# Kernel optimization log

Measured on AMD Instinct MI355X. Metric: run time of the kernel, lower is better.

## Reference

```python
import math
import jax
import jax.numpy as jnp
from jax import lax
import numpy as np

D_MODEL = 2048
BATCH = 1
SEQ = 16384
DEPTH = 4

MEM_LEN = 256
EPS = 1e-6
DN_HEADS = 8
DN_DK = 128
DN_DV = 128
DN_CONV = 4
DN_CHUNK = 64
SWA_HEADS = 8
SWA_KV_HEADS = 2
SWA_DH = 64
WINDOW = 128
SB_HEADS = 4
SB_DH = 128
SB_BLOCK = 128
X_HEADS = 4
X_DH = 128
D_FF = 4096
FFN_CONV = 3
N_BRANCH = 3

DN_QK_WIDTH = DN_HEADS * DN_DK
DN_WIDTH = DN_HEADS * DN_DV
SWA_WIDTH = SWA_HEADS * SWA_DH
SWA_KV_WIDTH = SWA_KV_HEADS * SWA_DH
SB_WIDTH = SB_HEADS * SB_DH
X_WIDTH = X_HEADS * X_DH
IN_SIZES = (2 * DN_QK_WIDTH + DN_WIDTH, DN_WIDTH, DN_HEADS, DN_HEADS, SWA_WIDTH, 2 * SWA_KV_WIDTH, 3 * SB_WIDTH, N_BRANCH * D_MODEL)
IN_COLS = sum(IN_SIZES)


def rmsnorm(x, g):
    xf = x.astype(jnp.float32)
    y = xf * lax.rsqrt(jnp.mean(xf * xf, axis=-1, keepdims=True) + EPS)
    return (y * g.astype(jnp.float32)).astype(x.dtype)


def l2norm(x):
    xf = x.astype(jnp.float32)
    return xf * lax.rsqrt(jnp.sum(xf * xf, axis=-1, keepdims=True) + EPS)


def causal_dwconv(x, w):
    width = w.shape[0]
    seq = x.shape[1]
    xp = jnp.pad(x, ((0, 0), (width - 1, 0), (0, 0)))
    out = xp[:, 0:seq] * w[0]
    for i in range(1, width):
        out = out + xp[:, i:i + seq] * w[i]
    return out


def split_cols(t, sizes):
    offsets = [int(o) for o in np.cumsum(sizes)[:-1]]
    return jnp.split(t, offsets, axis=-1)


def alibi_slopes(n):
    return jnp.exp2(-8.0 * (jnp.arange(n, dtype=jnp.float32) + 1.0) / n)


def gated_delta_rule(q, k, v, g, beta):
    bsz, seq, heads, dk = q.shape
    dv = v.shape[-1]
    c = DN_CHUNK
    n = seq // c
    f32 = jnp.float32

    def chunks(t):
        return t.astype(f32).reshape(bsz, n, c, heads, -1).transpose(0, 1, 3, 2, 4)

    qc = chunks(q) * (dk ** -0.5)
    kc = chunks(k)
    vc = chunks(v)
    gc = jnp.cumsum(g.astype(f32).reshape(bsz, n, c, heads).transpose(0, 1, 3, 2), axis=-1)
    bc = beta.astype(f32).reshape(bsz, n, c, heads).transpose(0, 1, 3, 2)[..., None]
    causal = jnp.tril(jnp.ones((c, c), dtype=bool))
    strict = jnp.tril(jnp.ones((c, c), dtype=bool), -1)
    diff = gc[..., :, None] - gc[..., None, :]
    decay = jnp.where(causal, jnp.exp(jnp.where(causal, diff, 0.0)), 0.0)
    kb = kc * bc
    kk = jnp.einsum('bnhid,bnhjd->bnhij', kb, kc) * decay
    t_mat = jnp.eye(c, dtype=f32) + jnp.where(strict, kk, 0.0)
    u = lax.linalg.triangular_solve(t_mat, vc * bc, left_side=True, lower=True, unit_diagonal=True)
    w = lax.linalg.triangular_solve(t_mat, kb * jnp.exp(gc)[..., None], left_side=True, lower=True, unit_diagonal=True)
    qk = jnp.einsum('bnhid,bnhjd->bnhij', qc, kc) * decay
    q_dec = qc * jnp.exp(gc)[..., None]
    k_dec = kc * jnp.exp(gc[..., -1:] - gc)[..., None]
    g_last = jnp.exp(gc[..., -1])

    def step(state, xs):
        qk_n, qd_n, kd_n, u_n, w_n, gl_n = xs
        v_new = u_n - jnp.einsum('bhcd,bhde->bhce', w_n, state)
        o = jnp.einsum('bhcd,bhde->bhce', qd_n, state) + jnp.einsum('bhij,bhje->bhie', qk_n, v_new)
        state = state * gl_n[..., None, None] + jnp.einsum('bhcd,bhce->bhde', kd_n, v_new)
        return state, o

    xs = tuple(jnp.moveaxis(t, 1, 0) for t in (qk, q_dec, k_dec, u, w, g_last))
    state0 = jnp.zeros((bsz, heads, dk, dv), f32)
    _, o = lax.scan(step, state0, xs)
    return o.transpose(1, 0, 3, 2, 4).reshape(bsz, seq, heads, dv)


def sliding_window_gqa(q, k, v, sinks):
    bsz, seq = q.shape[:2]
    n = seq // WINDOW
    grp = SWA_HEADS // SWA_KV_HEADS
    qb = q.reshape(bsz, n, WINDOW, SWA_KV_HEADS, grp, SWA_DH)

    def band(t):
        tb = t.reshape(bsz, n, WINDOW, SWA_KV_HEADS, SWA_DH)
        prev = jnp.pad(tb, ((0, 0), (1, 0), (0, 0), (0, 0), (0, 0)))[:, :-1]
        return jnp.concatenate([prev, tb], axis=2)

    kb = band(k)
    vb = band(v)
    s = jnp.einsum('bnqhgd,bnkhd->bnhgqk', qb, kb).astype(jnp.float32) * (SWA_DH ** -0.5)
    qi = jnp.arange(WINDOW)[:, None]
    kj = jnp.arange(2 * WINDOW)[None, :]
    dist = qi + WINDOW - kj
    blk = jnp.arange(n)[:, None, None]
    valid = (dist >= 0) & (dist < WINDOW) & (blk * WINDOW + kj - WINDOW >= 0)
    slopes = alibi_slopes(SWA_HEADS).reshape(SWA_KV_HEADS, grp)[:, :, None, None]
    s = s - slopes * dist.astype(jnp.float32)
    s = jnp.where(valid[None, :, None, None], s, -jnp.inf)
    sink = sinks.astype(jnp.float32).reshape(SWA_KV_HEADS, grp)[:, :, None, None]
    m = jnp.maximum(jnp.max(s, axis=-1, keepdims=True), sink)
    p = jnp.exp(s - m)
    p = p / (jnp.sum(p, axis=-1, keepdims=True) + jnp.exp(sink - m))
    o = jnp.einsum('bnhgqk,bnkhd->bnqhgd', p.astype(vb.dtype), vb)
    return o.reshape(bsz, seq, SWA_WIDTH)


def stick_breaking_attention(q, k, v):
    bsz, seq, heads, dh = q.shape
    n = seq // SB_BLOCK
    f32 = jnp.float32
    tri_incl = jnp.tril(jnp.ones((SB_BLOCK, SB_BLOCK), f32))
    tri_blocks = jnp.tril(jnp.ones((n, n), f32), -1)
    scale = dh ** -0.5
    outs = []
    for i in range(n):
        nk = i + 1
        length = nk * SB_BLOCK
        q_blk = q[:, i * SB_BLOCK:(i + 1) * SB_BLOCK]
        k_blk = k[:, :length]
        v_blk = v[:, :length]
        z = jnp.einsum('bqhd,bshd->bhqs', q_blk, k_blk).astype(f32) * scale
        qpos = i * SB_BLOCK + jnp.arange(SB_BLOCK)
        valid = jnp.arange(length)[None, :] < qpos[:, None]
        zm = jnp.where(valid, z, -jnp.inf)
        l = jax.nn.log_sigmoid(-zm).reshape(bsz, heads, SB_BLOCK, nk, SB_BLOCK)
        rev_in = jnp.einsum('bhqnj,js->bhqns', l, tri_incl)
        after = jnp.einsum('bhqm,mn->bhqn', jnp.sum(l, axis=-1), tri_blocks[:nk, :nk])
        rev = (rev_in + after[..., None]).reshape(bsz, heads, SB_BLOCK, length)
        a = jnp.exp(zm + rev)
        outs.append(jnp.einsum('bhqs,bshd->bqhd', a.astype(v.dtype), v_blk))
    o = jnp.concatenate(outs, axis=1)
    return o.reshape(bsz, seq, heads * dh)


def hybrid_mixer(xn, w_in, dn_conv, dn_a_log, dn_dt_bias, dn_norm, swa_sinks, w_br_dn, w_br_swa, w_br_sb, w_o):
    bsz, seq, _ = xn.shape
    proj = xn @ w_in
    dn_qkv, dn_z, dn_a, dn_b, swa_q, swa_kv, sb_qkv, gates = split_cols(proj, IN_SIZES)
    dn_qkv = jax.nn.silu(causal_dwconv(dn_qkv, dn_conv))
    q, k, v = split_cols(dn_qkv, (DN_QK_WIDTH, DN_QK_WIDTH, DN_WIDTH))
    q = l2norm(q.reshape(bsz, seq, DN_HEADS, DN_DK))
    k = l2norm(k.reshape(bsz, seq, DN_HEADS, DN_DK))
    v = v.reshape(bsz, seq, DN_HEADS, DN_DV)
    g = -jnp.exp(dn_a_log.astype(jnp.float32)) * jax.nn.softplus(dn_a.astype(jnp.float32) + dn_dt_bias.astype(jnp.float32))
    beta = jax.nn.sigmoid(dn_b.astype(jnp.float32))
    o_dn = gated_delta_rule(q, k, v, g, beta)
    o_dn = rmsnorm(o_dn, dn_norm) * jax.nn.silu(dn_z.reshape(bsz, seq, DN_HEADS, DN_DV).astype(jnp.float32))
    y_dn = o_dn.reshape(bsz, seq, DN_WIDTH).astype(xn.dtype)
    swa_k, swa_v = split_cols(swa_kv, (SWA_KV_WIDTH, SWA_KV_WIDTH))
    y_swa = sliding_window_gqa(swa_q.reshape(bsz, seq, SWA_HEADS, SWA_DH), swa_k.reshape(bsz, seq, SWA_KV_HEADS, SWA_DH), swa_v.reshape(bsz, seq, SWA_KV_HEADS, SWA_DH), swa_sinks)
    sb_q, sb_k, sb_v = split_cols(sb_qkv, (SB_WIDTH, SB_WIDTH, SB_WIDTH))
    y_sb = stick_breaking_attention(sb_q.reshape(bsz, seq, SB_HEADS, SB_DH), sb_k.reshape(bsz, seq, SB_HEADS, SB_DH), sb_v.reshape(bsz, seq, SB_HEADS, SB_DH))
    gate = jax.nn.sigmoid(gates).reshape(bsz, seq, N_BRANCH, D_MODEL)
    merged = gate[:, :, 0] * (y_dn @ w_br_dn) + gate[:, :, 1] * (y_swa @ w_br_swa) + gate[:, :, 2] * (y_sb @ w_br_sb)
    return merged @ w_o


def memory_cross_attention(hn, mem_n, w_xq, w_xkv, w_xo):
    bsz, seq, _ = hn.shape
    q = (hn @ w_xq).reshape(bsz, seq, X_HEADS, X_DH)
    kv = (mem_n @ w_xkv).reshape(bsz, mem_n.shape[1], 2, X_HEADS, X_DH)
    s = jnp.einsum('bqhd,bmhd->bhqm', q, kv[:, :, 0]).astype(jnp.float32) * (X_DH ** -0.5)
    p = jax.nn.softmax(s, axis=-1)
    o = jnp.einsum('bhqm,bmhd->bqhd', p.astype(kv.dtype), kv[:, :, 1])
    return o.reshape(bsz, seq, X_WIDTH) @ w_xo


def conv_ffn(hn, w_up, ffn_conv, w_down):
    up = causal_dwconv(hn @ w_up, ffn_conv)
    gate, val = jnp.split(up, 2, axis=-1)
    return (jax.nn.silu(gate) * val) @ w_down


def setup_inputs(seed: int = 0) -> dict:
    key = jax.random.key(seed)
    ks = jax.random.split(key, 24)
    f32 = jnp.float32

    def dense(k, shape, fan_in):
        return jax.random.normal(k, shape, f32) * (fan_in ** -0.5)

    def gain(k, shape):
        return 1.0 + 0.02 * jax.random.normal(k, shape, f32)

    dt = jnp.exp(jax.random.uniform(ks[6], (DEPTH, DN_HEADS), f32, minval=math.log(1e-3), maxval=math.log(0.1)))
    return {
        'x': jax.random.normal(ks[0], (BATCH, SEQ, D_MODEL), f32),
        'mem': jax.random.normal(ks[1], (BATCH, MEM_LEN, D_MODEL), f32),
        'norm_mix': gain(ks[2], (DEPTH, D_MODEL)),
        'w_in': dense(ks[3], (DEPTH, D_MODEL, IN_COLS), D_MODEL),
        'dn_conv': dense(ks[4], (DEPTH, DN_CONV, 2 * DN_QK_WIDTH + DN_WIDTH), DN_CONV),
        'dn_a_log': jnp.log(jax.random.uniform(ks[5], (DEPTH, DN_HEADS), f32, minval=1.0, maxval=16.0)),
        'dn_dt_bias': dt + jnp.log(-jnp.expm1(-dt)),
        'dn_norm': gain(ks[7], (DEPTH, DN_DV)),
        'swa_sinks': 0.5 * jax.random.normal(ks[8], (DEPTH, SWA_HEADS), f32),
        'w_br_dn': dense(ks[9], (DEPTH, DN_WIDTH, D_MODEL), DN_WIDTH),
        'w_br_swa': dense(ks[10], (DEPTH, SWA_WIDTH, D_MODEL), SWA_WIDTH),
        'w_br_sb': dense(ks[11], (DEPTH, SB_WIDTH, D_MODEL), SB_WIDTH),
        'w_o': dense(ks[12], (DEPTH, D_MODEL, D_MODEL), D_MODEL),
        'norm_xattn': gain(ks[13], (DEPTH, D_MODEL)),
        'norm_mem': gain(ks[14], (DEPTH, D_MODEL)),
        'w_xq': dense(ks[15], (DEPTH, D_MODEL, X_WIDTH), D_MODEL),
        'w_xkv': dense(ks[16], (DEPTH, D_MODEL, 2 * X_WIDTH), D_MODEL),
        'w_xo': dense(ks[17], (DEPTH, X_WIDTH, D_MODEL), X_WIDTH),
        'norm_ffn': gain(ks[18], (DEPTH, D_MODEL)),
        'w_up': dense(ks[19], (DEPTH, D_MODEL, 2 * D_FF), D_MODEL),
        'ffn_conv': dense(ks[20], (DEPTH, FFN_CONV, 2 * D_FF), FFN_CONV),
        'w_down': dense(ks[21], (DEPTH, D_FF, D_MODEL), D_FF),
        'norm_final': gain(ks[22], (D_MODEL,)),
# ... rest of the reference not shown
```

## Files before the change

### kernel.hip

```cpp
#include <hip/hip_runtime.h>
#include <cstdio>
#include <cstdint>

#define GAS __attribute__((address_space(1)))
#define LAS __attribute__((address_space(3)))
typedef unsigned short bf16;
typedef unsigned u32x4 __attribute__((ext_vector_type(4)));
typedef unsigned u32x2 __attribute__((ext_vector_type(2)));
typedef float f32x4 __attribute__((ext_vector_type(4)));
typedef float f32x2 __attribute__((ext_vector_type(2)));
typedef short bf16x8 __attribute__((ext_vector_type(8)));

constexpr int S_ = 16384, D_ = 2048, DEPTH_ = 4, MEML = 256, DFF = 4096;
constexpr int NPROJ = 12800;
constexpr int PC_DNQ = 0, PC_DNK = 1024, PC_DNV = 2048, PC_A = 3072, PC_B = 3080, PC_SBK = 3328, PC_GATE = 3840, PC_Z = 9984,
              PC_SWAQ = 11008, PC_SWAK = 11520, PC_SWAV = 11648, PC_SBQ = 11776, PC_SBV = 12288;
constexpr int NPART_A = 4096, NPART_B = NPROJ - NPART_A;
constexpr int IN_COLS_SRC = 12560;
constexpr float EPS_ = 1e-6f;

constexpr size_t MiB = 1u << 20;
constexpr size_t WS_CTL = 0, CTL_ZERO_BYTES = 1 * MiB;
constexpr size_t WS_WIN = 2 * MiB;
constexpr size_t WS_WUP = 202 * MiB;
// ... 5 lines not shown
constexpr size_t WS_WXQ = 458 * MiB;
constexpr size_t WS_WXKV = 466 * MiB;
constexpr size_t WS_WXO = 482 * MiB;
constexpr size_t WS_XN = 490 * MiB;
constexpr size_t WS_PROJ = 554 * MiB;
constexpr size_t WS_UP = 554 * MiB;
constexpr size_t WS_ACT = 810 * MiB;
constexpr size_t WS_DPREP = 954 * MiB;
constexpr size_t WS_ORAW = 1146 * MiB;
constexpr size_t WS_Y = 1210 * MiB;
constexpr size_t WS_MRG = 1274 * MiB;
constexpr size_t WS_MRGB = 1402 * MiB;
constexpr size_t WS_XQ = 1466 * MiB;
constexpr size_t WS_XO = 1482 * MiB;
constexpr size_t WS_KV = 1498 * MiB;
constexpr size_t WS_MEMN = 1500 * MiB;
constexpr size_t WS_GL = 1504 * MiB;
constexpr size_t WS_SSQ = 1506 * MiB, SSQ_BYTES = 2 * MiB;
constexpr size_t WS_OPB = 1508 * MiB;
constexpr size_t WS_END = 1540 * MiB;
constexpr int CW_BAR = 4096;
constexpr int CW_BAR2 = 8192;
constexpr int CW_B1CNT = 12288;
constexpr int CW_PREPCNT = 14336;
constexpr int CW_KMAX = 16384;

constexpr int RING_BYTES = 131072;
constexpr int LDSCTL_OFF = 162816, MISC_OFF = LDSCTL_OFF + 320;
constexpr int LDS_BYTES = 163840;
constexpr int NWAVES = 8;

#define LDS_WAIT() asm volatile("s_waitcnt lgkmcnt(0)" ::: "memory")
#define VM_WAIT() asm volatile("s_waitcnt vmcnt(0)" ::: "memory")
__device__ __forceinline__ unsigned cvt_pk_bf16(float lo, float hi) { unsigned r; asm volatile("v_cvt_pk_bf16_f32 %0, %1, %2" : "=v"(r) : "v"(lo), "v"(hi)); return r; }
__device__ __forceinline__ float bf_lo(unsigned w) { return __uint_as_float(w << 16); }
__device__ __forceinline__ float bf_hi(unsigned w) { return __uint_as_float(w & 0xffff0000u); }
__device__ __forceinline__ float bf2f(bf16 b) { return __uint_as_float(((unsigned)b) << 16); }
__device__ __forceinline__ float wave_sum(float v) {
#pragma unroll
    for (int o = 1; o < 64; o <<= 1) v += __shfl_xor(v, o);
    return v;
}
__device__ __forceinline__ float wave_max(float v) {
#pragma unroll
    for (int o = 1; o < 64; o <<= 1) v = fmaxf(v, __shfl_xor(v, o));
    return v;
}
// ... 347 lines not shown
    f32x4 gq[8];
#pragma unroll
    for (int j = 0; j < 8; ++j) gq[j] = gr[64 * j];
#pragma unroll
    for (int j = 0; j < 8; ++j) { const f32x4 gv = gq[j]; u32x2 w; w.x = cvt_pk_bf16(v[j].x * rstd * gv.x, v[j].y * rstd * gv.y); w.y = cvt_pk_bf16(v[j].z * rstd * gv.z, v[j].w * rstd * gv.w); o8[64 * j] = w; }
}
__device__ __forceinline__ void rms_row_f32_inplace(float* xrow, const float* g, int lane) {
    f32x4* xr = (f32x4*)xrow + lane; f32x4 v[8]; float s = 0.f;
#pragma unroll
    for (int j = 0; j < 8; ++j) { v[j] = xr[64 * j]; s += (v[j].x * v[j].x + v[j].y * v[j].y) + (v[j].z * v[j].z + v[j].w * v[j].w); }
    const float rstd = rsqrtf(wave_sum(s) * (1.f / D_) + EPS_);
    const f32x4* gr = (const f32x4*)g + lane;
#pragma unroll
    for (int j = 0; j < 8; ++j) { const f32x4 gv = gr[64 * j]; xr[64 * j] = v[j] * rstd * gv; }
}
__device__ __forceinline__ float red16(float v) { v += __shfl_xor(v, 1); v += __shfl_xor(v, 2); v += __shfl_xor(v, 4); v += __shfl_xor(v, 8); return v; }

typedef float f32x16 __attribute__((ext_vector_type(16)));
typedef __bf16 bf2v __attribute__((ext_vector_type(2)));
__device__ __forceinline__ unsigned pk2(float lo, float hi) { const f32x2 v = {lo, hi}; return __builtin_bit_cast(unsigned, __builtin_convertvector(v, bf2v)); }
#define MFMA16(a, b, c) __builtin_amdgcn_mfma_f32_16x16x32_bf16((a), (b), (c), 0, 0, 0)
#define MFMA32(a, b, c) __builtin_amdgcn_mfma_f32_32x32x16_bf16((a), (b), (c), 0, 0, 0)
constexpr int DU_NKW = 0, DU_QP = 32768, DU_BM = 49152, DU_OP = 81920, DU_BYTES = 98304;
constexpr int P_K = 0, P_Q = 17408, P_QD = 34816, P_VBT = 52224, P_KBGT = 70656, P_KDT = 89088, P_TINV = 107520, P_QK = 116736, P_T11T = 125952, P_M1T = 128512, P_SM = 131072, P_CW = 131584, P_PS = 137728;
constexpr int LDK = 136, LDT = 72, LDL = 68, LDS40 = 40;
__device__ __forceinline__ void st_dev8(unsigned char* p, u32x2 v) { __hip_atomic_store((unsigned long long*)p, __builtin_bit_cast(unsigned long long, v), __ATOMIC_RELAXED, __HIP_MEMORY_SCOPE_AGENT); }
__device__ __forceinline__ bf16x8 ldfrag(const LAS bf16* mat, int ld, int row0, int k0, int fr, int fq) { return *(const LAS bf16x8*)(mat + (row0 + fr) * ld + k0 + 8 * fq); }

__device__ __forceinline__ void delta_prep_unit(LAS unsigned char* lds, const bf16* proj, const float* convw  , float a_log, float dt_bias, unsigned char* dst  , float* gl_out, bf16* opb,
                                                int t0, int hd, int tid_in, unsigned* prev_cnt  ) {
    const int tid = launder_v(tid_in);
    const int lane = tid & 63, wave = __builtin_amdgcn_readfirstlane(tid >> 6), fr = lane & 15, fq = lane >> 4;
    LAS bf16* Kk = (LAS bf16*)(lds + P_K); LAS bf16* Qq = (LAS bf16*)(lds + P_Q); LAS bf16* QD = (LAS bf16*)(lds + P_QD);
    LAS bf16* VBT = (LAS bf16*)(lds + P_VBT); LAS bf16* KBGT = (LAS bf16*)(lds + P_KBGT); LAS bf16* KDT = (LAS bf16*)(lds + P_KDT);
    LAS bf16* TINV = (LAS bf16*)(lds + P_TINV); LAS bf16* QK = (LAS bf16*)(lds + P_QK); LAS bf16* T11T = (LAS bf16*)(lds + P_T11T); LAS bf16* M1T = (LAS bf16*)(lds + P_M1T);
    LAS float* Lf = (LAS float*)(lds + P_Q); LAS float* gcs = (LAS float*)(lds + P_SM); LAS float* bts = gcs + 64;
    const float scale = 0.08838834764831845f;
    __syncthreads();
    if (wave == 0) {
        const float a = bf2f(proj[(size_t)(t0 + lane) * NPROJ + PC_A + hd]), b = bf2f(proj[(size_t)(t0 + lane) * NPROJ + PC_B + hd]);
        float g = -__expf(a_log) * softplusf_(a + dt_bias);
#pragma unroll
        for (int off = 1; off < 64; off <<= 1) { const float nb = __shfl_up(g, off); if (lane >= off) g += nb; }
        gcs[lane] = g; bts[lane] = sigmoidf_(b);
        if (lane == 63) __hip_atomic_store(gl_out, __expf(g), __ATOMIC_RELAXED, __HIP_MEMORY_SCOPE_AGENT);
    }
    LAS bf16* RAW = (LAS bf16*)lds;
    const LAS float* CW = (const LAS float*)(lds + P_CW);
    {
        u32x4 rv[7];
#pragma unroll
        for (int q7 = 0; q7 < 7; ++q7) { const int ci = tid + 512 * q7, r = ci / 48, cc = ci % 48, sec = cc >> 4, c8 = cc & 15; const int tt = t0 - 3 + r;
            rv[q7] = (u32x4){0u, 0u, 0u, 0u};
            if (ci < 67 * 48 && tt >= 0) rv[q7] = *(const u32x4*)(proj + (size_t)tt * NPROJ + sec * 1024 + hd * 128 + 8 * c8); }
#pragma unroll
        for (int q7 = 0; q7 < 7; ++q7) { const int ci = tid + 512 * q7, r = ci / 48, cc = ci % 48; if (ci < 67 * 48) *(LAS u32x4*)(RAW + r * 392 + 8 * cc) = rv[q7]; }
    }
    asm volatile("s_waitcnt vmcnt(0)" ::: "memory");
    __syncthreads();
    if (prev_cnt && tid == 0) { __builtin_amdgcn_fence(__ATOMIC_RELEASE, "workgroup"); (void)xb_add(prev_cnt, 1u); }
    const int tok = lane, js = wave;
    LAS float* PS = (LAS float*)(lds + P_PS);
    float qv[16], kv[16], vv[16];
#pragma unroll
    for (int sec = 0; sec < 3; ++sec) {
        float acc[16];
#pragma unroll
        for (int i = 0; i < 16; ++i) acc[i] = 0.f;
#pragma unroll
        for (int tap = 0; tap < 4; ++tap) {
            const LAS bf16* rp = RAW + (tok + tap) * 392 + sec * 128 + 16 * js;
            const u32x4 r0 = *(const LAS u32x4*)rp, r1 = *(const LAS u32x4*)(rp + 8);
            const LAS float* wp = CW + tap * 384 + sec * 128 + 16 * js;
            const f32x4 w0 = *(const LAS f32x4*)(wp), w1 = *(const LAS f32x4*)(wp + 4), w2 = *(const LAS f32x4*)(wp + 8), w3 = *(const LAS f32x4*)(wp + 12);
            acc[0] += w0.x * bf_lo(r0.x); acc[1] += w0.y * bf_hi(r0.x); acc[2] += w0.z * bf_lo(r0.y); acc[3] += w0.w * bf_hi(r0.y);
            acc[4] += w1.x * bf_lo(r0.z); acc[5] += w1.y * bf_hi(r0.z); acc[6] += w1.z * bf_lo(r0.w); acc[7] += w1.w * bf_hi(r0.w);
            acc[8] += w2.x * bf_lo(r1.x); acc[9] += w2.y * bf_hi(r1.x); acc[10] += w2.z * bf_lo(r1.y); acc[11] += w2.w * bf_hi(r1.y);
            acc[12] += w3.x * bf_lo(r1.z); acc[13] += w3.y * bf_hi(r1.z); acc[14] += w3.z * bf_lo(r1.w); acc[15] += w3.w * bf_hi(r1.w);
        }
        float ss = 0.f;
#pragma unroll
        for (int i = 0; i < 16; ++i) { acc[i] = siluf_(acc[i]); ss += acc[i] * acc[i]; }
        if (sec < 2) PS[(sec * 8 + js) * 64 + tok] = ss;
// ... 47 lines not shown
    __syncthreads();
#pragma unroll
    for (int rep = 0; rep < 2; ++rep) {
        const int id = wave + 8 * rep, it = id >> 2, jt = id & 3;
        const int i = 16 * it + fr, j0 = 16 * jt + 4 * fq;
        f32x4 v = z4;
        if (it >= jt) {
            f32x4 acc = z4;
#pragma unroll
            for (int ks = 0; ks < 4; ++ks) acc = MFMA16(ldfrag(Kk, LDK, 16 * jt, 32 * ks, fr, fq), ldfrag(Kk, LDK, 16 * it, 32 * ks, fr, fq), acc);
            const float gi = gcs[i], bi = bts[i];
#pragma unroll
            for (int r = 0; r < 4; ++r) v[r] = (i > j0 + r) ? bi * acc[r] * __expf(gi - gcs[j0 + r]) : 0.f;
        }
        *(LAS f32x4*)(Lf + i * LDL + j0) = v;
        if ((it >= 2) != (jt >= 2)) { u32x2 o; o.x = pk2(v[0], v[1]); o.y = pk2(v[2], v[3]); *(LAS u32x2*)(TINV + i * LDT + j0) = o; }
    }
    __syncthreads();
    if (wave < 2) {
        const int off = 32 * wave, c = lane & 31;
        float A[32];
#pragma unroll
        for (int i = 0; i < 32; ++i) {
            const float lrow = Lf[(off + i) * LDL + off + c];
            float a0 = -lrow, a1 = 0.f;
#pragma unroll
            for (int j = 0; j < i; ++j) { const float s = __uint_as_float(__builtin_amdgcn_readlane(__float_as_uint(lrow), j)); if (j & 1) a1 -= s * A[j]; else a0 -= s * A[j]; }
            A[i] = a0 + a1;
        }
        if (lane < 32) {
#pragma unroll
            for (int j = 0; j < 32; ++j) TINV[(off + j) * LDT + off + c] = (bf16)(pk2(A[j] + (j == c ? 1.f : 0.f), 0.f) & 0xffffu);
            if (wave == 0) {
#pragma unroll
                for (int j = 0; j < 32; j += 2) *(LAS unsigned*)(T11T + c * LDS40 + j) = pk2(A[j] + (j == c ? 1.f : 0.f), A[j + 1] + (j + 1 == c ? 1.f : 0.f));
            }
        }
    }
    __syncthreads();
    if (wave < 4) {
        const int mt = wave >> 1, nt = wave & 1;
        const f32x4 acc = MFMA16(ldfrag(TINV, LDT, 32 + 16 * mt, 0, fr, fq), ldfrag(T11T, LDS40, 16 * nt, 0, fr, fq), z4);
        u32x2 o; o.x = pk2(acc[0], acc[1]); o.y = pk2(acc[2], acc[3]);
        *(LAS u32x2*)(M1T + (16 * nt + fr) * LDS40 + 16 * mt + 4 * fq) = o;
    }
    __syncthreads();
    if (wave < 4) {
// ... 5 lines not shown
    __syncthreads();
    {
        bf16x8 at[4][2];
#pragma unroll
        for (int mt = 0; mt < 4; ++mt)
#pragma unroll
            for (int ks = 0; ks < 2; ++ks) at[mt][ks] = ldfrag(TINV, LDT, 16 * mt, 32 * ks, fr, fq);
        bf16x8 bv[2], bk[2];
#pragma unroll
        for (int ks = 0; ks < 2; ++ks) { bv[ks] = ldfrag(VBT, LDT, 16 * wave, 32 * ks, fr, fq); bk[ks] = ldfrag(KBGT, LDT, 16 * wave, 32 * ks, fr, fq); }
        f32x4 au[4], aw[4];
#pragma unroll
        for (int mt = 0; mt < 4; ++mt) { au[mt] = z4; aw[mt] = z4;
#pragma unroll
            for (int ks = 0; ks < 2; ++ks) { au[mt] = MFMA16(at[mt][ks], bv[ks], au[mt]); aw[mt] = MFMA16(at[mt][ks], bk[ks], aw[mt]); } }
#pragma unroll
        for (int mt = 0; mt < 4; ++mt) {
            u32x2 o; o.x = pk2(au[mt][0], au[mt][1]); o.y = pk2(au[mt][2], au[mt][3]); *(LAS u32x2*)(VBT + (16 * wave + fr) * LDT + 16 * mt + 4 * fq) = o;
            o.x = pk2(aw[mt][0], aw[mt][1]); o.y = pk2(aw[mt][2], aw[mt][3]); *(LAS u32x2*)(KBGT + (16 * wave + fr) * LDT + 16 * mt + 4 * fq) = o;
        }
    }
    __syncthreads();
    LAS bf16* UT = VBT; LAS bf16* WT = KBGT;
    {
        bf16x8 kd[2];
#pragma unroll
        for (int ks = 0; ks < 2; ++ks) kd[ks] = ldfrag(KDT, LDT, 16 * wave, 32 * ks, fr, fq);
#pragma unroll 2
        for (int nt = 0; nt < 8; ++nt) {
            f32x4 an = z4, ab = z4;
#pragma unroll
            for (int ks = 0; ks < 2; ++ks) { an = MFMA16(ldfrag(WT, LDT, 16 * nt, 32 * ks, fr, fq), kd[ks], an); ab = MFMA16(kd[ks], ldfrag(UT, LDT, 16 * nt, 32 * ks, fr, fq), ab); }
            { const int m = 16 * wave + fr; u32x2 o; o.x = pk2(-an[0], -an[1]); o.y = pk2(-an[2], -an[3]);
              st_dev8(dst + DU_NKW + ((((m >> 5) * 8 + nt) * 64 + (m & 31) + 32 * (fq & 1)) * 16) + 8 * (fq >> 1), o); }
            { const int dv = 16 * nt + fr, d = 16 * wave + 4 * fq, rr = d & 31; u32x2 o; o.x = pk2(ab[0], ab[1]); o.y = pk2(ab[2], ab[3]);
              st_dev8(dst + DU_BM + (((((dv >> 5) * 4 + (d >> 5)) * 64 + (dv & 31) + 32 * ((rr >> 2) & 1)) * 16 + 4 * (rr >> 3)) * 2), o); }
        }
    }
    {
        bf16x8 wt[2], ut[2];
#pragma unroll
        for (int ks = 0; ks < 2; ++ks) { wt[ks] = ldfrag(WT, LDT, 16 * wave, 32 * ks, fr, fq); ut[ks] = ldfrag(UT, LDT, 16 * wave, 32 * ks, fr, fq); }
#pragma unroll 2
        for (int it = 0; it < 4; ++it) {
            f32x4 aq = z4, ao = z4;
#pragma unroll
            for (int ks = 0; ks < 2; ++ks) { const bf16x8 qf = ldfrag(QK, LDT, 16 * it, 32 * ks, fr, fq); aq = MFMA16(wt[ks], qf, aq); ao = MFMA16(ut[ks], qf, ao); }
            { const int i = 16 * it + fr; const u32x2 qd = *(const LAS u32x2*)(QD + i * LDK + 16 * wave + 4 * fq);
              u32x2 o; o.x = pk2(bf_lo(qd.x) - aq[0], bf_hi(qd.x) - aq[1]); o.y = pk2(bf_lo(qd.y) - aq[2], bf_hi(qd.y) - aq[3]);
              st_dev8(dst + DU_QP + ((((i >> 5) * 8 + wave) * 64 + (i & 31) + 32 * (fq & 1)) * 16) + 8 * (fq >> 1), o); }
            { u32x2 o; o.x = pk2(ao[0], ao[1]); o.y = pk2(ao[2], ao[3]); *(u32x2*)(opb + (size_t)(t0 + 16 * it + fr) * 1024 + hd * 128 + 16 * wave + 4 * fq) = o; }
        }
    }
}

__device__ __forceinline__ void delta_scan_head(LAS unsigned char* lds, const unsigned char* dprep  , const float* gl, bf16* oraw, int hd, int tid, unsigned* blk_cnt  , unsigned* tmo) {
    const int lane = tid & 63, wave = __builtin_amdgcn_readfirstlane(tid >> 6);
    constexpr int NCH = S_ / 64, SLOT = 49152, OBUF = 3 * SLOT;
    const unsigned char* ub = dprep + (size_t)hd * (S_ / 64) * DU_BYTES;
    constexpr size_t CSTEP = (size_t)DU_BYTES;
    volatile LAS unsigned* MISCW = (volatile LAS unsigned*)(lds + MISC_OFF);
    __syncthreads();
    const unsigned sv0 = MISCW[8], sv1 = MISCW[9], sv2 = MISCW[10], sv3 = MISCW[11];
#define SCAN_BLOCK_READY(b_) do { XB_SPIN(xb_ld(blk_cnt + (b_)) < 32u, tmo); __builtin_amdgcn_fence(__ATOMIC_ACQUIRE, "agent"); asm volatile("s_waitcnt vmcnt(0)" ::: "memory"); } while (0)
    if (tid == 0) SCAN_BLOCK_READY(0);
    __syncthreads();
#define SCAN_STAGE(n_, slot_) do { const unsigned char* src_ = ub + (size_t)(n_) * CSTEP + lane * 16; \
        _Pragma("unroll") for (int q_ = 0; q_ < 24; ++q_) { const int idx_ = (wave - 4) + 2 * q_; \
            __builtin_amdgcn_global_load_lds((const unsigned*)(src_ + idx_ * 1024), (LAS unsigned*)(lds + (slot_) * SLOT + idx_ * 1024), 16, 0, 0); } } while (0)
#define SCAN_FLUSH(n_) do { const int v_ = wave - 6; u32x4 t_[8]; \
        _Pragma("unroll") for (int i_ = 0; i_ < 8; ++i_) { const int tok_ = 32 * v_ + 4 * i_ + (lane >> 4), ck_ = (lane & 15) ^ (tok_ & 15); t_[i_] = *(const LAS u32x4*)(lds + OBUF + tok_ * 256 + ck_ * 16); } \
        _Pragma("unroll") for (int i_ = 0; i_ < 8; ++i_) { const int tok_ = 32 * v_ + 4 * i_ + (lane >> 4); *(u32x4*)(oraw + (size_t)(64 * (n_) + tok_) * 1024 + hd * 128 + 8 * (lane & 15)) = t_[i_]; } } while (0)
    if (wave >= 6) {
        __builtin_amdgcn_s_barrier(); asm volatile("" ::: "memory");
#pragma unroll 1
        for (int n = 0; n < NCH; ++n) {
            if (n > 0) SCAN_FLUSH(n - 1);
            asm volatile("s_waitcnt lgkmcnt(0)" ::: "memory");
            __builtin_amdgcn_s_barrier(); asm volatile("" ::: "memory");
            __builtin_amdgcn_s_barrier(); asm volatile("" ::: "memory");
        }
        SCAN_FLUSH(NCH - 1);
    } else if (wave >= 4) {
        SCAN_STAGE(0, 0); SCAN_STAGE(1, 1);
        asm volatile("s_waitcnt vmcnt(24)" ::: "memory");
        __builtin_amdgcn_s_barrier(); asm volatile("" ::: "memory");
#pragma unroll 1
        for (int n = 0; n < NCH; ++n) {
            if (((n + 3) & 31) == 0 && n + 3 < NCH) SCAN_BLOCK_READY((n + 3) >> 5);
            if (n + 2 < NCH) { SCAN_STAGE(n + 2, (n + 2) % 3); asm volatile("s_waitcnt vmcnt(24)" ::: "memory"); }
            else asm volatile("s_waitcnt vmcnt(0)" ::: "memory");
            __builtin_amdgcn_s_barrier(); asm volatile("" ::: "memory");
            __builtin_amdgcn_s_barrier(); asm volatile("" ::: "memory");
        }
    } else {
        f32x16 Sacc[4];
#pragma unroll
        for (int mt = 0; mt < 4; ++mt)
#pragma unroll
            for (int r = 0; r < 16; ++r) Sacc[mt][r] = 0.f;
        u32x4 bc[16];
        float gq2[2];
#pragma unroll
        for (int par = 0; par < 2; ++par) {
            const u32x4* bp = (const u32x4*)(ub + (size_t)par * CSTEP + DU_BM + (size_t)(wave * 4 * 64 + lane) * 32);
#pragma unroll
            for (int mt = 0; mt < 4; ++mt) { bc[8 * par + 2 * mt] = bp[mt * 128]; bc[8 * par + 2 * mt + 1] = bp[mt * 128 + 1]; }
            gq2[par] = gl[par * 8 + hd];
        }
        asm volatile("" ::: "memory");
        __builtin_amdgcn_s_barrier(); asm volatile("" ::: "memory");
#pragma unroll 1
// ... 44 lines not shown
#undef SCAN_FIDX
#undef SCAN_PACK
#undef SCAN_CINIT
#pragma unroll
            for (int f = 16; f < 48 - PD; ++f) { __builtin_amdgcn_sched_group_barrier(0x008, 1, 0); __builtin_amdgcn_sched_group_barrier(0x100, 1, 0); }
            __builtin_amdgcn_sched_group_barrier(0x008, PD, 0);
            asm volatile("s_waitcnt lgkmcnt(0)" ::: "memory");
            __builtin_amdgcn_s_barrier(); asm volatile("" ::: "memory");
#pragma unroll
            for (int mt = 0; mt < 2; ++mt) { const int tok = 32 * mt + (lane & 31);
#pragma unroll
                for (int gq = 0; gq < 4; ++gq) { u32x2 w; w.x = pk2(oacc[mt][4 * gq], oacc[mt][4 * gq + 1]); w.y = pk2(oacc[mt][4 * gq + 2], oacc[mt][4 * gq + 3]);
                    *(LAS u32x2*)(lds + OBUF + tok * 256 + (((4 * wave + gq) ^ (tok & 15)) * 16) + 8 * (lane >> 5)) = w; } }
            asm volatile("s_waitcnt lgkmcnt(0)" ::: "memory");
            __builtin_amdgcn_s_barrier(); asm volatile("" ::: "memory");
          }
        }
    }
    __syncthreads();
    if (tid == 0) { MISCW[8] = sv0; MISCW[9] = sv1; MISCW[10] = sv2; MISCW[11] = sv3; }
    __syncthreads();
#undef SCAN_STAGE
#undef SCAN_FLUSH
#undef SCAN_BLOCK_READY
}

__device__ __forceinline__ int vt_pos(int key) { const int kk = key & 15; return (key & ~15) + 8 * ((kk >> 2) & 1) + 4 * (kk >> 3) + (kk & 3); }
template <int DH, int NKEYS>
__device__ __forceinline__ void stage_k(LAS bf16* Kl, const bf16* __restrict__ src, int gld, int kbase, int tid, bool zero) {
    constexpr int CPR = DH / 8, NIT = NKEYS * CPR / 512;
    u32x4 v[NIT];
#pragma unroll
    for (int it = 0; it < NIT; ++it) { const int ci = tid + 512 * it, r = ci / CPR, c = ci % CPR; const unsigned z0 = (unsigned)launder_v(0); v[it] = (u32x4){z0, z0, z0, z0}; if (!zero) v[it] = *(const u32x4*)(src + (size_t)r * gld + 8 * c); }
#pragma unroll
    for (int it = 0; it < NIT; ++it) { const int ci = tid + 512 * it, r = ci / CPR, c = ci % CPR; *(LAS u32x4*)(Kl + (kbase + r) * (DH + 8) + 8 * c) = v[it]; }
}
template <int DH, int NKEYS>
__device__ __forceinline__ void stage_vt(LAS bf16* Vt, int ldv, const bf16* __restrict__ src, int gld, int kbase, int tid, bool zero) {
    constexpr int CPR = DH / 8, NIT = NKEYS * CPR / 512;
    u32x4 v[NIT];
#pragma unroll
    for (int it = 0; it < NIT; ++it) { const int ci = tid + 512 * it, r = ci % NKEYS, c = ci / NKEYS; const unsigned z0 = (unsigned)launder_v(0); v[it] = (u32x4){z0, z0, z0, z0}; if (!zero) v[it] = *(const u32x4*)(src + (size_t)r * gld + 8 * c); }
#pragma unroll
    for (int it = 0; it < NIT; ++it) { const int ci = tid + 512 * it, r = ci % NKEYS, c = ci / NKEYS;
        LAS bf16* d = Vt + (8 * c) * ldv + vt_pos(kbase + r); const u32x4 w = v[it];
        d[0] = (bf16)(w.x & 0xffffu); d[ldv] = (bf16)(w.x >> 16); d[2 * ldv] = (bf16)(w.y & 0xffffu); d[3 * ldv] = (bf16)(w.y >> 16);
        d[4 * ldv] = (bf16)(w.z & 0xffffu); d[5 * ldv] = (bf16)(w.z >> 16); d[6 * ldv] = (bf16)(w.w & 0xffffu); d[7 * ldv] = (bf16)(w.w >> 16); }
// ... 334 lines not shown
        CONVERT_WEIGHTS(0, -1, gw, NGW);
#pragma unroll 1
        for (int m = gw; m < S_; m += NGW) {
            const f32x4* xr = (const f32x4*)(AIN(0) + (size_t)m * D_) + lane; u32x2* o8 = (u32x2*)(XN + (size_t)m * D_) + lane; float ss = 0.f;
            f32x4 xv[8];
#pragma unroll
            for (int j = 0; j < 8; ++j) xv[j] = xr[64 * j];
#pragma unroll
            for (int j = 0; j < 8; ++j) { const f32x4 v = xv[j]; ss += (v.x * v.x + v.y * v.y) + (v.z * v.z + v.w * v.w); u32x2 w; w.x = cvt_pk_bf16(v.x, v.y); w.y = cvt_pk_bf16(v.z, v.w); o8[64 * j] = w; }
            ss = wave_sum(ss); if (lane == 0) SSQ[m] = (unsigned long long)(ss * 1048576.f); }
#pragma unroll 1
        for (int it = gw; it < 4 * MEML; it += NGW) { const int l = it / MEML, m = it % MEML;
            rms_row_bf16(AIN(1) + (size_t)m * D_, AIN(14) + l * D_, MEMN + ((size_t)l * MEML + m) * D_, lane); }
    }
    GRID_BAR();

#pragma unroll 1
    for (int l = 0; l < DEPTH_; ++l) {

        { WS_PTRS(); pg8::Gemm g{XN, Win_t + (size_t)l * NPROJ * D_, S_, NPART_A, D_, D_, D_}; pg8::StaticOrder SO; SO.init(S_, NPART_A, G, bx);
          pg8::EpiProj E{PROJ, NPROJ, SSQ + (size_t)(3 * l) * S_, GATES, PC_GATE, NPART_A};
          pg8::gemm_phase<pg8::EpiProj, pg8::StaticOrder, true>(lds, g, SO, E); }
        GRID_BAR();
        { PHASE_IDS();
        if (bx < 8) delta_scan_head(lds, DPREP, GL, ORAW, bx, tid, ctl + CW_PREPCNT + l * 64 + bx * 8, ctl + CW_BAR);
        else {
            { float kmax = 0.f;
#pragma unroll 1
              for (int t = gw - 8 * NWAVES; t < S_; t += NGW - 8 * NWAVES) { const u32x4 r = *(const u32x4*)(PROJ + (size_t)t * NPROJ + PC_SBK + 8 * lane); float ss = dot8(r, r); ss = red16(ss); kmax = fmaxf(kmax, ss); }
              if ((lane & 15) == 0) atomicMax(ctl + CW_KMAX + l * 64 + (lane >> 4), __float_as_uint(kmax));
              const float* convw = AIN(4) + (size_t)l * 4 * 3072; const float* alog = AIN(5) + l * 8; const float* dtb = AIN(6) + l * 8;
              int cur_hd = -1; unsigned* prevc = nullptr;
              const int j = bx - 8, NSH = G - 8, nfull = ((S_ / 64) * 8 / NSH) * NSH, nrem = (S_ / 64) * 8 - nfull, jx = (NSH == 248) ? j - 184 : j;
#pragma unroll 1
              for (int k = 0; k < (S_ / 64) * 8 / NSH + 1; ++k) {
                int u = j + k * NSH;
                if (u >= nfull) { if (jx < 0 || jx >= nrem) break; u = nfull + jx; }
                const int hd = u & 7;
                if (hd != cur_hd) {
                    __syncthreads();
                    for (int i = tid; i < 4 * 384; i += NWAVES * 64) { const int tap = i / 384, c = i % 384; ((LAS float*)(lds + P_CW))[i] = convw[tap * 3072 + (c >> 7) * 1024 + hd * 128 + (c & 127)]; }
                    cur_hd = hd; }
                delta_prep_unit(lds, PROJ, convw, alog[hd], dtb[hd], DPREP + ((size_t)hd * (S_ / 64) + (u >> 3)) * DU_BYTES, GL + u, OPB, (u >> 3) * 64, hd, tid, prevc);
                prevc = ctl + CW_PREPCNT + l * 64 + hd * 8 + (u >> 8); }
              asm volatile("s_waitcnt vmcnt(0)" ::: "memory");
              __syncthreads();
              if (prevc && tid == 0) { __builtin_amdgcn_fence(__ATOMIC_RELEASE, "workgroup"); (void)xb_add(prevc, 1u); }
              __syncthreads(); }
            const int late = (bx >> 3) & 1;
            if (late) { CONVERT_WEIGHTS(-1, l, gw - 8 * NWAVES, NGW - 8 * NWAVES); __syncthreads(); }
            { pg8::Gemm g{XN, Win_t + (size_t)l * NPROJ * D_ + (size_t)PC_SWAQ * D_, S_, NPROJ - PC_SWAQ, D_, D_, D_}; pg8::StaticOrder SO; SO.init(S_, NPROJ - PC_SWAQ, G - 8, bx - 8);
              pg8::EpiBf16 E{PROJ + PC_SWAQ, NPROJ, SSQ + (size_t)(3 * l) * S_};
              pg8::gemm_phase<pg8::EpiBf16, pg8::StaticOrder, true>(lds, g, SO, E); }
            asm volatile("s_waitcnt vmcnt(0)" ::: "memory");
            __syncthreads();
            if (tid == 0) { __builtin_amdgcn_fence(__ATOMIC_RELEASE, "agent"); asm volatile("s_waitcnt vmcnt(0)" ::: "memory"); (void)xb_add(ctl + CW_B1CNT + l * 64, 1u); }
            { const int cB = (bx - 8 + 56) % (G - 8);
              pg8::Gemm g{XN, Win_t + (size_t)l * NPROJ * D_ + (size_t)NPART_A * D_, S_, PC_SWAQ - NPART_A, D_, D_, D_}; pg8::StaticOrder SO; SO.init(S_, PC_SWAQ - NPART_A, G - 8, cB);
              pg8::EpiProj E{PROJ + NPART_A, NPROJ, SSQ + (size_t)(3 * l) * S_, GATES + (NPART_A - PC_GATE), 0, PC_GATE + 6144 - NPART_A};
              pg8::gemm_phase<pg8::EpiProj, pg8::StaticOrder, true>(lds, g, SO, E); }
            if (tid == 0) { unsigned* bar0 = ctl + CW_BAR; XB_SPIN(xb_ld(ctl + CW_B1CNT + l * 64) < (unsigned)(G - 8), bar0); __builtin_amdgcn_fence(__ATOMIC_ACQUIRE, "agent"); asm volatile("s_waitcnt vmcnt(0)" ::: "memory"); }
            __syncthreads();
            {
              const int j = bx - 8, NSH = G - 8;
              const float* sinks = AIN(8) + l * 8;
              int u0, u1, u2;
              if (NSH == 248) {
                  const bool shortg = (j >= 184 && j < 192) || j >= 200;
                  if (shortg) { const int si = j < 192 ? j - 184 : 8 + (j - 200); u0 = 2 * si; u1 = 2 * si + 1; u2 = 256 + si; }
                  else { const int li = j < 184 ? j : j - 8;
                      if (li < 144) { u0 = 112 + li; u1 = 256 + 56 + li; u2 = -1; }
// ... 91 lines not shown
```

Measured before the change: 9.496 ms.

## Move delta prep to its own grid phase with async LDS prefetch

The gated-DeltaNet chunk prep no longer overlaps with the scan through per-block ready counters. It now runs as its own phase across all workgroups, followed by a grid barrier before the scan. The next chunk's raw projection rows and a/b gate values are prefetched straight into LDS with global_load_lds while the current chunk's final MFMAs run, and the agent-scope atomic stores become plain stores. This removes counter spinning and per-unit load latency, but adds a full grid barrier and gives up the overlap of prep with the scan and the SWA/SB projection GEMMs.

Measured after the change: 9.464 ms. Within noise of the previous version (-0.3%).

```diff
diff --git a/kernel.hip b/kernel.hip
--- a/kernel.hip
+++ b/kernel.hip
@@ -51,7 +51,7 @@
 constexpr int CW_BAR = 4096;
 constexpr int CW_BAR2 = 8192;
 constexpr int CW_B1CNT = 12288;
-constexpr int CW_PREPCNT = 14336;
+constexpr int CW_ZERO16 = 200000;
 constexpr int CW_KMAX = 16384;
 
 constexpr int RING_BYTES = 131072;
@@ -445,13 +445,26 @@
 #define MFMA16(a, b, c) __builtin_amdgcn_mfma_f32_16x16x32_bf16((a), (b), (c), 0, 0, 0)
 #define MFMA32(a, b, c) __builtin_amdgcn_mfma_f32_32x32x16_bf16((a), (b), (c), 0, 0, 0)
 constexpr int DU_NKW = 0, DU_QP = 32768, DU_BM = 49152, DU_OP = 81920, DU_BYTES = 98304;
-constexpr int P_K = 0, P_Q = 17408, P_QD = 34816, P_VBT = 52224, P_KBGT = 70656, P_KDT = 89088, P_TINV = 107520, P_QK = 116736, P_T11T = 125952, P_M1T = 128512, P_SM = 131072, P_CW = 131584, P_PS = 137728;
+constexpr int P_K = 0, P_Q = 17408, P_VBT = 52736, P_KBGT = 71168, P_KDT = 89600, P_TINV = 108032, P_QK = 117248, P_T11T = 126464, P_M1T = 129024, P_SM = 131584, P_CW = 132096, P_PS = 138240, P_QD = 142336, P_AB = 159744;
 constexpr int LDK = 136, LDT = 72, LDL = 68, LDS40 = 40;
-__device__ __forceinline__ void st_dev8(unsigned char* p, u32x2 v) { __hip_atomic_store((unsigned long long*)p, __builtin_bit_cast(unsigned long long, v), __ATOMIC_RELAXED, __HIP_MEMORY_SCOPE_AGENT); }
 __device__ __forceinline__ bf16x8 ldfrag(const LAS bf16* mat, int ld, int row0, int k0, int fr, int fq) { return *(const LAS bf16x8*)(mat + (row0 + fr) * ld + k0 + 8 * fq); }
 
+__device__ __forceinline__ void prep_stage_raw(LAS unsigned char* lds, const bf16* proj, const unsigned char* zero16, int t0, int hd, int tid) {
+    const int lane = tid & 63, wave = __builtin_amdgcn_readfirstlane(tid >> 6);
+#pragma unroll
+    for (int q = 0; q < 7; ++q) {
+        const int grp = wave + 8 * q, i = grp * 64 + lane, r = i / 49, c = i % 49, tt = t0 - 3 + r;
+        const unsigned char* src = (c < 48 && tt >= 0) ? (const unsigned char*)(proj + (size_t)tt * NPROJ + (c >> 4) * 1024 + hd * 128 + 8 * (c & 15)) : zero16;
+        if (i < 67 * 49) __builtin_amdgcn_global_load_lds((const unsigned*)src, (LAS unsigned*)(lds + grp * 1024), 16, 0, 0);
+    }
+    if (wave == 0) {
+        const bf16* ap = proj + (size_t)(t0 + lane) * NPROJ + (hd & ~1);
+        __builtin_amdgcn_global_load_lds((const unsigned*)(ap + PC_A), (LAS unsigned*)(lds + P_AB), 4, 0, 0);
+        __builtin_amdgcn_global_load_lds((const unsigned*)(ap + PC_B), (LAS unsigned*)(lds + P_AB + 256), 4, 0, 0);
+    }
+}
 __device__ __forceinline__ void delta_prep_unit(LAS unsigned char* lds, const bf16* proj, const float* convw  , float a_log, float dt_bias, unsigned char* dst  , float* gl_out, bf16* opb,
-                                                int t0, int hd, int tid_in, unsigned* prev_cnt  ) {
+                                                int t0, int hd, int tid_in, const unsigned char* zero16, int next_t0) {
     const int tid = launder_v(tid_in);
     const int lane = tid & 63, wave = __builtin_amdgcn_readfirstlane(tid >> 6), fr = lane & 15, fq = lane >> 4;
     LAS bf16* Kk = (LAS bf16*)(lds + P_K); LAS bf16* Qq = (LAS bf16*)(lds + P_Q); LAS bf16* QD = (LAS bf16*)(lds + P_QD);
@@ -459,29 +472,20 @@
     LAS bf16* TINV = (LAS bf16*)(lds + P_TINV); LAS bf16* QK = (LAS bf16*)(lds + P_QK); LAS bf16* T11T = (LAS bf16*)(lds + P_T11T); LAS bf16* M1T = (LAS bf16*)(lds + P_M1T);
     LAS float* Lf = (LAS float*)(lds + P_Q); LAS float* gcs = (LAS float*)(lds + P_SM); LAS float* bts = gcs + 64;
     const float scale = 0.08838834764831845f;
-    __syncthreads();
+    asm volatile("s_waitcnt lgkmcnt(0)" ::: "memory"); __builtin_amdgcn_s_barrier(); asm volatile("" ::: "memory");
+    asm volatile("s_waitcnt vmcnt(16)" ::: "memory");
     if (wave == 0) {
-        const float a = bf2f(proj[(size_t)(t0 + lane) * NPROJ + PC_A + hd]), b = bf2f(proj[(size_t)(t0 + lane) * NPROJ + PC_B + hd]);
+        const unsigned aw = *(const LAS unsigned*)(lds + P_AB + lane * 4), bw = *(const LAS unsigned*)(lds + P_AB + 256 + lane * 4);
+        const float a = (hd & 1) ? bf_hi(aw) : bf_lo(aw), b = (hd & 1) ? bf_hi(bw) : bf_lo(bw);
         float g = -__expf(a_log) * softplusf_(a + dt_bias);
 #pragma unroll
         for (int off = 1; off < 64; off <<= 1) { const float nb = __shfl_up(g, off); if (lane >= off) g += nb; }
         gcs[lane] = g; bts[lane] = sigmoidf_(b);
-        if (lane == 63) __hip_atomic_store(gl_out, __expf(g), __ATOMIC_RELAXED, __HIP_MEMORY_SCOPE_AGENT);
-    }
+        if (lane == 63) *gl_out = __expf(g);
+    }
+    asm volatile("s_waitcnt lgkmcnt(0)" ::: "memory"); __builtin_amdgcn_s_barrier(); asm volatile("" ::: "memory");
     LAS bf16* RAW = (LAS bf16*)lds;
     const LAS float* CW = (const LAS float*)(lds + P_CW);
-    {
-        u32x4 rv[7];
-#pragma unroll
-        for (int q7 = 0; q7 < 7; ++q7) { const int ci = tid + 512 * q7, r = ci / 48, cc = ci % 48, sec = cc >> 4, c8 = cc & 15; const int tt = t0 - 3 + r;
-            rv[q7] = (u32x4){0u, 0u, 0u, 0u};
-            if (ci < 67 * 48 && tt >= 0) rv[q7] = *(const u32x4*)(proj + (size_t)tt * NPROJ + sec * 1024 + hd * 128 + 8 * c8); }
-#pragma unroll
-        for (int q7 = 0; q7 < 7; ++q7) { const int ci = tid + 512 * q7, r = ci / 48, cc = ci % 48; if (ci < 67 * 48) *(LAS u32x4*)(RAW + r * 392 + 8 * cc) = rv[q7]; }
-    }
-    asm volatile("s_waitcnt vmcnt(0)" ::: "memory");
-    __syncthreads();
-    if (prev_cnt && tid == 0) { __builtin_amdgcn_fence(__ATOMIC_RELEASE, "workgroup"); (void)xb_add(prev_cnt, 1u); }
     const int tok = lane, js = wave;
     LAS float* PS = (LAS float*)(lds + P_PS);
     float qv[16], kv[16], vv[16];
@@ -575,7 +579,8 @@
         float A[32];
 #pragma unroll
         for (int i = 0; i < 32; ++i) {
-            const float lrow = Lf[(off + i) * LDL + off + c];
+            float lrow = Lf[(off + i) * LDL + off + c];
+            if (i > 0) asm volatile("" : "+v"(lrow) : "v"(A[i - 1]));
             float a0 = -lrow, a1 = 0.f;
 #pragma unroll
             for (int j = 0; j < i; ++j) { const float s = __uint_as_float(__builtin_amdgcn_readlane(__float_as_uint(lrow), j)); if (j & 1) a1 -= s * A[j]; else a0 -= s * A[j]; }
@@ -627,6 +632,10 @@
     }
     __syncthreads();
     LAS bf16* UT = VBT; LAS bf16* WT = KBGT;
+    if (next_t0 >= 0) {
+        prep_stage_raw(lds, proj, zero16, next_t0, hd, tid);
+    }
+    asm volatile("" ::: "memory"); __builtin_amdgcn_sched_barrier(0);
     {
         bf16x8 kd[2];
 #pragma unroll
@@ -637,9 +646,9 @@
 #pragma unroll
             for (int ks = 0; ks < 2; ++ks) { an = MFMA16(ldfrag(WT, LDT, 16 * nt, 32 * ks, fr, fq), kd[ks], an); ab = MFMA16(kd[ks], ldfrag(UT, LDT, 16 * nt, 32 * ks, fr, fq), ab); }
             { const int m = 16 * wave + fr; u32x2 o; o.x = pk2(-an[0], -an[1]); o.y = pk2(-an[2], -an[3]);
-              st_dev8(dst + DU_NKW + ((((m >> 5) * 8 + nt) * 64 + (m & 31) + 32 * (fq & 1)) * 16) + 8 * (fq >> 1), o); }
+              *(u32x2*)(dst + DU_NKW + ((((m >> 5) * 8 + nt) * 64 + (m & 31) + 32 * (fq & 1)) * 16) + 8 * (fq >> 1)) = o; }
             { const int dv = 16 * nt + fr, d = 16 * wave + 4 * fq, rr = d & 31; u32x2 o; o.x = pk2(ab[0], ab[1]); o.y = pk2(ab[2], ab[3]);
-              st_dev8(dst + DU_BM + (((((dv >> 5) * 4 + (d >> 5)) * 64 + (dv & 31) + 32 * ((rr >> 2) & 1)) * 16 + 4 * (rr >> 3)) * 2), o); }
+              *(u32x2*)(dst + DU_BM + (((((dv >> 5) * 4 + (d >> 5)) * 64 + (dv & 31) + 32 * ((rr >> 2) & 1)) * 16 + 4 * (rr >> 3)) * 2)) = o; }
         }
     }
     {
@@ -653,13 +662,13 @@
             for (int ks = 0; ks < 2; ++ks) { const bf16x8 qf = ldfrag(QK, LDT, 16 * it, 32 * ks, fr, fq); aq = MFMA16(wt[ks], qf, aq); ao = MFMA16(ut[ks], qf, ao); }
             { const int i = 16 * it + fr; const u32x2 qd = *(const LAS u32x2*)(QD + i * LDK + 16 * wave + 4 * fq);
               u32x2 o; o.x = pk2(bf_lo(qd.x) - aq[0], bf_hi(qd.x) - aq[1]); o.y = pk2(bf_lo(qd.y) - aq[2], bf_hi(qd.y) - aq[3]);
-              st_dev8(dst + DU_QP + ((((i >> 5) * 8 + wave) * 64 + (i & 31) + 32 * (fq & 1)) * 16) + 8 * (fq >> 1), o); }
+              *(u32x2*)(dst + DU_QP + ((((i >> 5) * 8 + wave) * 64 + (i & 31) + 32 * (fq & 1)) * 16) + 8 * (fq >> 1)) = o; }
             { u32x2 o; o.x = pk2(ao[0], ao[1]); o.y = pk2(ao[2], ao[3]); *(u32x2*)(opb + (size_t)(t0 + 16 * it + fr) * 1024 + hd * 128 + 16 * wave + 4 * fq) = o; }
         }
     }
 }
 
-__device__ __forceinline__ void delta_scan_head(LAS unsigned char* lds, const unsigned char* dprep  , const float* gl, bf16* oraw, int hd, int tid, unsigned* blk_cnt  , unsigned* tmo) {
+__device__ __forceinline__ void delta_scan_head(LAS unsigned char* lds, const unsigned char* dprep  , const float* gl, bf16* oraw, int hd, int tid) {
     const int lane = tid & 63, wave = __builtin_amdgcn_readfirstlane(tid >> 6);
     constexpr int NCH = S_ / 64, SLOT = 49152, OBUF = 3 * SLOT;
     const unsigned char* ub = dprep + (size_t)hd * (S_ / 64) * DU_BYTES;
@@ -667,8 +676,6 @@
     volatile LAS unsigned* MISCW = (volatile LAS unsigned*)(lds + MISC_OFF);
     __syncthreads();
     const unsigned sv0 = MISCW[8], sv1 = MISCW[9], sv2 = MISCW[10], sv3 = MISCW[11];
-#define SCAN_BLOCK_READY(b_) do { XB_SPIN(xb_ld(blk_cnt + (b_)) < 32u, tmo); __builtin_amdgcn_fence(__ATOMIC_ACQUIRE, "agent"); asm volatile("s_waitcnt vmcnt(0)" ::: "memory"); } while (0)
-    if (tid == 0) SCAN_BLOCK_READY(0);
     __syncthreads();
 #define SCAN_STAGE(n_, slot_) do { const unsigned char* src_ = ub + (size_t)(n_) * CSTEP + lane * 16; \
         _Pragma("unroll") for (int q_ = 0; q_ < 24; ++q_) { const int idx_ = (wave - 4) + 2 * q_; \
@@ -692,7 +699,6 @@
         __builtin_amdgcn_s_barrier(); asm volatile("" ::: "memory");
 #pragma unroll 1
         for (int n = 0; n < NCH; ++n) {
-            if (((n + 3) & 31) == 0 && n + 3 < NCH) SCAN_BLOCK_READY((n + 3) >> 5);
             if (n + 2 < NCH) { SCAN_STAGE(n + 2, (n + 2) % 3); asm volatile("s_waitcnt vmcnt(24)" ::: "memory"); }
             else asm volatile("s_waitcnt vmcnt(0)" ::: "memory");
             __builtin_amdgcn_s_barrier(); asm volatile("" ::: "memory");
@@ -783,7 +789,6 @@
     __syncthreads();
 #undef SCAN_STAGE
 #undef SCAN_FLUSH
-#undef SCAN_BLOCK_READY
 }
 
 __device__ __forceinline__ int vt_pos(int key) { const int kk = key & 15; return (key & ~15) + 8 * ((kk >> 2) & 1) + 4 * (kk >> 3) + (kk & 3); }
@@ -1164,31 +1169,32 @@
           pg8::EpiProj E{PROJ, NPROJ, SSQ + (size_t)(3 * l) * S_, GATES, PC_GATE, NPART_A};
           pg8::gemm_phase<pg8::EpiProj, pg8::StaticOrder, true>(lds, g, SO, E); }
         GRID_BAR();
+        { PHASE_IDS(); float kmax = 0.f;
+#pragma unroll 1
+          for (int t = gw; t < S_; t += NGW) { const u32x4 r = *(const u32x4*)(PROJ + (size_t)t * NPROJ + PC_SBK + 8 * lane); float ss = dot8(r, r); ss = red16(ss); kmax = fmaxf(kmax, ss); }
+          if ((lane & 15) == 0) atomicMax(ctl + CW_KMAX + l * 64 + (lane >> 4), __float_as_uint(kmax));
+          const float* convw = AIN(4) + (size_t)l * 4 * 3072; const float* alog = AIN(5) + l * 8; const float* dtb = AIN(6) + l * 8;
+          int cur_hd = -1;
+          const unsigned char* zero16 = (const unsigned char*)(ctl + CW_ZERO16);
+          float alog_c = 0.f, dtb_c = 0.f;
+          if (bx < (S_ / 64) * 8) { const int u0 = bx, hd0 = u0 & 7, t00 = (u0 >> 3) * 64;
+              __syncthreads();
+              prep_stage_raw(lds, PROJ, zero16, t00, hd0, tid);
+              asm volatile("s_waitcnt vmcnt(0)" ::: "memory"); }
+#pragma unroll 1
+          for (int u = bx; u < (S_ / 64) * 8; u += G) { const int hd = u & 7;
+            if (hd != cur_hd) {
+                __syncthreads();
+                for (int i = tid; i < 4 * 384; i += NWAVES * 64) { const int tap = i / 384, c = i % 384; ((LAS float*)(lds + P_CW))[i] = convw[tap * 3072 + (c >> 7) * 1024 + hd * 128 + (c & 127)]; }
+                alog_c = alog[hd]; dtb_c = dtb[hd];
+                asm volatile("" : "+v"(alog_c), "+v"(dtb_c));
+                cur_hd = hd; }
+            delta_prep_unit(lds, PROJ, convw, alog_c, dtb_c, DPREP + ((size_t)hd * (S_ / 64) + (u >> 3)) * DU_BYTES, GL + u, OPB, (u >> 3) * 64, hd, tid, zero16, (u + G < (S_ / 64) * 8) ? ((u + G) >> 3) * 64 : -1); }
+          __syncthreads(); }
+        GRID_BAR();
         { PHASE_IDS();
-        if (bx < 8) delta_scan_head(lds, DPREP, GL, ORAW, bx, tid, ctl + CW_PREPCNT + l * 64 + bx * 8, ctl + CW_BAR);
+        if (bx < 8) delta_scan_head(lds, DPREP, GL, ORAW, bx, tid);
         else {
-            { float kmax = 0.f;
-#pragma unroll 1
-              for (int t = gw - 8 * NWAVES; t < S_; t += NGW - 8 * NWAVES) { const u32x4 r = *(const u32x4*)(PROJ + (size_t)t * NPROJ + PC_SBK + 8 * lane); float ss = dot8(r, r); ss = red16(ss); kmax = fmaxf(kmax, ss); }
-              if ((lane & 15) == 0) atomicMax(ctl + CW_KMAX + l * 64 + (lane >> 4), __float_as_uint(kmax));
-              const float* convw = AIN(4) + (size_t)l * 4 * 3072; const float* alog = AIN(5) + l * 8; const float* dtb = AIN(6) + l * 8;
-              int cur_hd = -1; unsigned* prevc = nullptr;
-              const int j = bx - 8, NSH = G - 8, nfull = ((S_ / 64) * 8 / NSH) * NSH, nrem = (S_ / 64) * 8 - nfull, jx = (NSH == 248) ? j - 184 : j;
-#pragma unroll 1
-              for (int k = 0; k < (S_ / 64) * 8 / NSH + 1; ++k) {
-                int u = j + k * NSH;
-                if (u >= nfull) { if (jx < 0 || jx >= nrem) break; u = nfull + jx; }
-                const int hd = u & 7;
-                if (hd != cur_hd) {
-                    __syncthreads();
-                    for (int i = tid; i < 4 * 384; i += NWAVES * 64) { const int tap = i / 384, c = i % 384; ((LAS float*)(lds + P_CW))[i] = convw[tap * 3072 + (c >> 7) * 1024 + hd * 128 + (c & 127)]; }
-                    cur_hd = hd; }
-                delta_prep_unit(lds, PROJ, convw, alog[hd], dtb[hd], DPREP + ((size_t)hd * (S_ / 64) + (u >> 3)) * DU_BYTES, GL + u, OPB, (u >> 3) * 64, hd, tid, prevc);
-                prevc = ctl + CW_PREPCNT + l * 64 + hd * 8 + (u >> 8); }
-              asm volatile("s_waitcnt vmcnt(0)" ::: "memory");
-              __syncthreads();
-              if (prevc && tid == 0) { __builtin_amdgcn_fence(__ATOMIC_RELEASE, "workgroup"); (void)xb_add(prevc, 1u); }
-              __syncthreads(); }
             const int late = (bx >> 3) & 1;
             if (late) { CONVERT_WEIGHTS(-1, l, gw - 8 * NWAVES, NGW - 8 * NWAVES); __syncthreads(); }
             { pg8::Gemm g{XN, Win_t + (size_t)l * NPROJ * D_ + (size_t)PC_SWAQ * D_, S_, NPROJ - PC_SWAQ, D_, D_, D_}; pg8::StaticOrder SO; SO.init(S_, NPROJ - PC_SWAQ, G - 8, bx - 8);
```
